# Performance work log

Hardware: AMD Instinct MI355X
Metric: run time of the kernel (lower is better)

Reference implementation:

```python
"""One inference step of a 4-layer YOCO-style hybrid decoder trunk (prompt group + sample group, same weights).

Layer pattern (DEPTH=4): [A, A, B, B]. Every layer is a macaron block:
  x += 0.5 * SwiGLU1(rmsnorm(x));  x += mixer(rmsnorm(x));  x += 0.5 * SwiGLU2(rmsnorm(x))
Mixer A: short gated convolution  y = W_out( B * conv3( C * U ) ),  [B|C|U] = h @ W_in (one combined projection).
Mixer B: sliding-window (128) grouped-query attention with learned per-head sinks, partial rotary
  (first quarter of head dims, theta 5e5) and QK RMS-norm. The K/V of both B layers is ONE shared
  K/V computed once from the residual stream after the last A layer (incl. its channel mixers).

Inputs:
  x_prompt   (BATCH, SEQ, D_MODEL)            positions 0..SEQ-1
  x_sample   (DEC_BATCH, DEC_SEQ, D_MODEL)    positions PAST_LEN..PAST_LEN+DEC_SEQ-1
  state_conv (N_A, DEC_BATCH, CONV_W-1, D_MODEL)  last 2 conv-input rows (C*U) per A layer
  cache_k    (DEC_BATCH, W_BUF, N_KV_HEADS, HEAD_DIM)  shared window K (normed, rotated), positions PAST_LEN-W_BUF..PAST_LEN-1
  cache_v    (DEC_BATCH, W_BUF, N_KV_HEADS, HEAD_DIM)  shared window V
  + weights.
Output tuple:
  (y_prompt (BATCH, SEQ, D_MODEL),
   y_sample (DEC_BATCH, DEC_SEQ, D_MODEL),
   new_state_conv_prompt (N_A, BATCH, CONV_W-1, D_MODEL),
   new_cache_k_prompt (BATCH, W_BUF, N_KV_HEADS, HEAD_DIM),
   new_cache_v_prompt (BATCH, W_BUF, N_KV_HEADS, HEAD_DIM),
   new_state_conv_sample (N_A, DEC_BATCH, CONV_W-1, D_MODEL),
   new_cache_k_sample (DEC_BATCH, W_BUF, N_KV_HEADS, HEAD_DIM),
   new_cache_v_sample (DEC_BATCH, W_BUF, N_KV_HEADS, HEAD_DIM))
"""
import math
import jax, jax.numpy as jnp
from jax import lax

D_MODEL = 1024
BATCH = 2
SEQ = 8192
DEPTH = 4
DEC_BATCH = 128
DEC_SEQ = 1
PAST_LEN = 8192

N_A = DEPTH // 2
N_B = DEPTH - N_A
CONV_W = 3
N_HEADS = 16
N_KV_HEADS = 4
HEAD_DIM = D_MODEL // N_HEADS
GROUP = N_HEADS // N_KV_HEADS
ROT_DIM = HEAD_DIM // 4
ROPE_THETA = 500000.0
WINDOW = 128
BLOCK = 128
D_FF = 2816
EPS = 1e-6
W_BUF = min(WINDOW, PAST_LEN)


def _rmsnorm(x, g):
    xf = x.astype(jnp.float32)
    y = xf * lax.rsqrt(jnp.mean(xf * xf, axis=-1, keepdims=True) + EPS)
    return (y * g.astype(jnp.float32)).astype(x.dtype)


def _swiglu(h, w_gate, w_up, w_down):
    return (jax.nn.silu(h @ w_gate) * (h @ w_up)) @ w_down


def _rope(x, pos):
    half = ROT_DIM // 2
    inv_freq = ROPE_THETA ** (-jnp.arange(0, ROT_DIM, 2, dtype=jnp.float32) / ROT_DIM)
    ang = pos.astype(jnp.float32)[:, None] * inv_freq[None, :]
    cos = jnp.cos(ang)[:, None, :]
    sin = jnp.sin(ang)[:, None, :]
    xr = x[..., :ROT_DIM].astype(jnp.float32)
    x1, x2 = xr[..., :half], xr[..., half:]
    rot = jnp.concatenate([x1 * cos - x2 * sin, x2 * cos + x1 * sin], axis=-1)
    return jnp.concatenate([rot.astype(x.dtype), x[..., ROT_DIM:]], axis=-1)


def _short_conv_mixer(h, conv_state, w_in, w_conv, w_out):
    S = h.shape[1]
    b, c, u = jnp.split(h @ w_in, 3, axis=-1)
    cu = c * u
    ext = jnp.concatenate([conv_state.astype(cu.dtype), cu], axis=1)
    conv = sum(w_conv[j] * ext[:, j:j + S] for j in range(CONV_W))
    y = (b * conv) @ w_out
    return y, ext[:, -(CONV_W - 1):]


def _shared_kv(x, pos, g_kv, w_kv, g_knorm):
    B, S, _ = x.shape
    kv = _rmsnorm(x, g_kv) @ w_kv
    k, v = jnp.split(kv, 2, axis=-1)
    k = k.reshape(B, S, N_KV_HEADS, HEAD_DIM)
    v = v.reshape(B, S, N_KV_HEADS, HEAD_DIM)
    k = _rope(_rmsnorm(k, g_knorm), pos)
    return k, v


def _queries(h, pos, w_q, g_qnorm):
    B, S, _ = h.shape
    q = (h @ w_q).reshape(B, S, N_HEADS, HEAD_DIM)
    return _rope(_rmsnorm(q, g_qnorm), pos)


def _sink_weights(s, valid, sinks):
    sk = sinks.astype(jnp.float32).reshape(N_KV_HEADS, GROUP)[:, :, None, None]
    s = jnp.where(valid, s, -jnp.inf)
    m = jnp.maximum(jnp.max(s, axis=-1, keepdims=True), sk)
    p = jnp.exp(s - m)
    return p / (jnp.sum(p, axis=-1, keepdims=True) + jnp.exp(sk - m))


def _banded_window_attention(q, k, v, sinks):
    B, S, _, _ = q.shape
    nblk = S // BLOCK
    qb = q.reshape(B, nblk, BLOCK, N_KV_HEADS, GROUP, HEAD_DIM)
    kb = k.reshape(B, nblk, BLOCK, N_KV_HEADS, HEAD_DIM)
    vb = v.reshape(B, nblk, BLOCK, N_KV_HEADS, HEAD_DIM)
    kk = jnp.concatenate([jnp.concatenate([jnp.zeros_like(kb[:, :1]), kb[:, :-1]], axis=1), kb], axis=2)
    vv = jnp.concatenate([jnp.concatenate([jnp.zeros_like(vb[:, :1]), vb[:, :-1]], axis=1), vb], axis=2)
    s = jnp.einsum('bnqhgd,bnshd->bnhgqs', qb, kk).astype(jnp.float32) * (1.0 / math.sqrt(HEAD_DIM))
    qi = jnp.arange(BLOCK)[:, None] + BLOCK
    kj = jnp.arange(2 * BLOCK)[None, :]
    rel = qi - kj
    band = (rel >= 0) & (rel < WINDOW)
    kpos = (jnp.arange(nblk)[:, None, None] - 1) * BLOCK + kj[None]
    valid = (band[None] & (kpos >= 0))[None, :, None, None]
    w = _sink_weights(s, valid, sinks)
    o = jnp.einsum('bnhgqs,bnshd->bnqhgd', w.astype(v.dtype), vv)
    return o.reshape(B, S, N_HEADS * HEAD_DIM)


def _cached_window_attention(q, k_new, v_new, cache_k, cache_v, sinks):
    Bd, Sd, _, _ = q.shape
    kk = jnp.concatenate([cache_k.astype(k_new.dtype), k_new], axis=1)
    vv = jnp.concatenate([cache_v.astype(v_new.dtype), v_new], axis=1)
    qg = q.reshape(Bd, Sd, N_KV_HEADS, GROUP, HEAD_DIM)
    s = jnp.einsum('bqhgd,bshd->bhgqs', qg, kk).astype(jnp.float32) * (1.0 / math.sqrt(HEAD_DIM))
    qpos = PAST_LEN + jnp.arange(Sd)
    kpos = jnp.concatenate([PAST_LEN - W_BUF + jnp.arange(W_BUF), PAST_LEN + jnp.arange(Sd)])
    rel = qpos[:, None] - kpos[None, :]
    valid = ((rel >= 0) & (rel < WINDOW))[None, None, None]
    w = _sink_weights(s, valid, sinks)
    o = jnp.einsum('bhgqs,bshd->bqhgd', w.astype(vv.dtype), vv)
    return o.reshape(Bd, Sd, N_HEADS * HEAD_DIM)


def _trunk(x, pos, conv_in, cache_k, cache_v,
           g_ffn1, w_ffn1_gate, w_ffn1_up, w_ffn1_down, g_mix,
           g_ffn2, w_ffn2_gate, w_ffn2_up, w_ffn2_down,
           w_in_a, conv_w, w_out_a, g_kv, w_kv, g_knorm,
           w_q, g_qnorm, sinks, w_o):
    new_conv = []
    k = v = None
    for i in range(DEPTH):
        if i == N_A:
            k, v = _shared_kv(x, pos, g_kv, w_kv, g_knorm)
        x = x + 0.5 * _swiglu(_rmsnorm(x, g_ffn1[i]), w_ffn1_gate[i], w_ffn1_up[i], w_ffn1_down[i])
        h = _rmsnorm(x, g_mix[i])
        if i < N_A:
            y, st = _short_conv_mixer(h, conv_in[i], w_in_a[i], conv_w[i], w_out_a[i])
            new_conv.append(st)
        else:
            j = i - N_A
            q = _queries(h, pos, w_q[j], g_qnorm[j])
            if cache_k is None:
                o = _banded_window_attention(q, k, v, sinks[j])
            else:
                o = _cached_window_attention(q, k, v, cache_k, cache_v, sinks[j])
            y = o @ w_o[j]
        x = x + y
        x = x + 0.5 * _swiglu(_rmsnorm(x, g_ffn2[i]), w_ffn2_gate[i], w_ffn2_up[i], w_ffn2_down[i])
    if cache_k is None:
        kb, vb = k[:, -W_BUF:], v[:, -W_BUF:]
    else:
        kb = jnp.concatenate([cache_k.astype(k.dtype), k], axis=1)[:, -W_BUF:]
        vb = jnp.concatenate([cache_v.astype(v.dtype), v], axis=1)[:, -W_BUF:]
    return x, jnp.stack(new_conv), kb, vb


def setup_inputs(seed: int = 0) -> dict:
    key = jax.random.key(seed)
    ks = jax.random.split(key, 24)

    def nrm(k, shape, scale):
        return jax.random.normal(k, shape, jnp.float32) * scale

    HKV = N_KV_HEADS * HEAD_DIM
    HQ = N_HEADS * HEAD_DIM
    return {
        "x_prompt": nrm(ks[0], (BATCH, SEQ, D_MODEL), 1.0),
        "x_sample": nrm(ks[1], (DEC_BATCH, DEC_SEQ, D_MODEL), 1.0),
        "state_conv": nrm(ks[2], (N_A, DEC_BATCH, CONV_W - 1, D_MODEL), 1.0),
        "cache_k": nrm(ks[3], (DEC_BATCH, W_BUF, N_KV_HEADS, HEAD_DIM), 1.0),
        "cache_v": nrm(ks[4], (DEC_BATCH, W_BUF, N_KV_HEADS, HEAD_DIM), 1.0),
        "g_ffn1": 1.0 + nrm(ks[5], (DEPTH, D_MODEL), 0.02),
        "w_ffn1_gate": nrm(ks[6], (DEPTH, D_MODEL, D_FF), D_MODEL ** -0.5),
        "w_ffn1_up": nrm(ks[7], (DEPTH, D_MODEL, D_FF), D_MODEL ** -0.5),
        "w_ffn1_down": nrm(ks[8], (DEPTH, D_FF, D_MODEL), D_FF ** -0.5),
        "g_mix": 1.0 + nrm(ks[9], (DEPTH, D_MODEL), 0.02),
        "g_ffn2": 1.0 + nrm(ks[10], (DEPTH, D_MODEL), 0.02),
        "w_ffn2_gate": nrm(ks[11], (DEPTH, D_MODEL, D_FF), D_MODEL ** -0.5),
        "w_ffn2_up": nrm(ks[12], (DEPTH, D_MODEL, D_FF), D_MODEL ** -0.5),
        "w_ffn2_down": nrm(ks[13], (DEPTH, D_FF, D_MODEL), D_FF ** -0.5),
        "w_in_a": nrm(ks[14], (N_A, D_MODEL, 3 * D_MODEL), D_MODEL ** -0.5),
        "conv_w": nrm(ks[15], (N_A, CONV_W, D_MODEL), CONV_W ** -0.5),
        "w_out_a": nrm(ks[16], (N_A, D_MODEL, D_MODEL), D_MODEL ** -0.5),
        "g_kv": 1.0 + nrm(ks[17], (D_MODEL,), 0.02),
        "w_kv": nrm(ks[18], (D_MODEL, 2 * HKV), D_MODEL ** -0.5),
        "g_knorm": 1.0 + nrm(ks[19], (HEAD_DIM,), 0.02),
        "w_q": nrm(ks[20], (N_B, D_MODEL, HQ), D_MODEL ** -0.5),
        "g_qnorm": 1.0 + nrm(ks[21], (N_B, HEAD_DIM), 0.02),
        "sinks": nrm(ks[22], (N_B, N_HEADS), 1.0),
        "w_o": nrm(ks[23], (N_B, HQ, D_MODEL), HQ ** -0.5),
    }


def reference(x_prompt, x_sample, state_conv, cache_k, cache_v,
              g_ffn1, w_ffn1_gate, w_ffn1_up, w_ffn1_down, g_mix,
              g_ffn2, w_ffn2_gate, w_ffn2_up, w_ffn2_down,
              w_in_a, conv_w, w_out_a, g_kv, w_kv, g_knorm,
              w_q, g_qnorm, sinks, w_o):
    weights = (g_ffn1, w_ffn1_gate, w_ffn1_up, w_ffn1_down, g_mix,
               g_ffn2, w_ffn2_gate, w_ffn2_up, w_ffn2_down,
               w_in_a, conv_w, w_out_a, g_kv, w_kv, g_knorm,
               w_q, g_qnorm, sinks, w_o)
    pos_p = jnp.arange(SEQ, dtype=jnp.int32)
    conv0 = jnp.zeros((N_A, x_prompt.shape[0], CONV_W - 1, D_MODEL), x_prompt.dtype)
    y_prompt, conv_p, k_p, v_p = _trunk(x_prompt, pos_p, conv0, None, None, *weights)
    pos_s = PAST_LEN + jnp.arange(x_sample.shape[1], dtype=jnp.int32)
    y_sample, conv_s, k_s, v_s = _trunk(x_sample, pos_s, state_conv, cache_k, cache_v, *weights)
    return (y_prompt, y_sample, conv_p, k_p, v_p, conv_s, k_s, v_s)
```

## Files before the change

### kernel.hip

```cpp
#include <hip/hip_runtime.h>
#include <hip/hip_cooperative_groups.h>
#include <cstdio>
#include <cstdint>
namespace cg = cooperative_groups;
#define N_LAUNCH_PER_PHASE 0
namespace pg8 {
#define PG8_LAS __attribute__((address_space(3)))
typedef unsigned short bf16_t;
typedef short bf16x8 __attribute__((ext_vector_type(8)));
typedef float f32x4 __attribute__((ext_vector_type(4)));
typedef unsigned u32x4 __attribute__((ext_vector_type(4)));
constexpr int BM = 256, BK = 64, HALF = 128, HTB = HALF * BK * 2  , STAGE_BYTES = 8 * HTB, NXCD = 8, WGM = 8;

__host__ __device__ __forceinline__ int lds_byte(int r, int c) { const int st = (r >> 4) * 2 + (c >> 5), rr = r & 15, cc = c & 31, ob = rr * 64 + cc * 2; return st * 1024 + (ob ^ (((ob >> 9) & 1) << 5)); }
__host__ __device__ __forceinline__ void stage_rc(int b, int& R, int& C) { const int st = b / 1024, sb = b % 1024, swz = sb ^ (((sb >> 9) & 1) << 5); R = (st >> 1) * 16 + swz / 64; C = (st & 1) * 32 + (swz % 64) / 2; }
__host__ __device__ __forceinline__ int perm32(int rho) { const int n = rho >> 4, i = rho & 15; return 8 * (i >> 2) + 4 * n + (i & 3); }

struct Unit { int pm, pn; };
struct Gemm { const bf16_t* A; const bf16_t* Bt; int M, N, K; };

struct StaticOrder {
    int nM, nN, nwg, G, c;
    __host__ __device__ void init(int M, int N, int G_, int c_) { nM = M / BM; nN = N / BM; nwg = nM * nN; G = G_; c = c_; }
    __host__ __device__ bool next(int i, Unit& u) const {
// ... 206 lines not shown
    }
    for (;;) {
        const bool has_next = S.next(ui + 1, nxt);
        const char* nA = has_next ? (const char*)g.A + (size_t)nxt.pm * tstep : cA; const char* nB = has_next ? (const char*)g.Bt + (size_t)nxt.pn * tstep : cB;
        for (int t = 0; t < nt; t += 2) {
            const bool last = (t == nt - 2);
            const char* a1 = cA + (size_t)(t + 1) * kstep;
            const char* a2 = last ? nA : cA + (size_t)(t + 2) * kstep; const char* b2 = last ? nB : cB + (size_t)(t + 2) * kstep;
            const char* a3 = a2 + kstep; const char* b3 = b2 + kstep;
            if (last && has_next) S.a_ready(nxt);
            if constexpr (SP2) {
            PG8_LDB(B0, 0, 0); PG8_LDB(B1, 0, 1); PG8_SCHED; PG8_LDA(At, 0, 0); PG8_STAGE(PG8_SA(1, 1), a1 + hstep, voffA);
            PG8_WAIT_V(8); PG8_WAIT_L(0); PG8_BAR; PG8_MMA(0, 0, At, B0); PG8_MMA(0, 1, At, B1); PG8_BAR; PG8_SCHED;
            PG8_LDA(At, 0, 1); PG8_STAGE(PG8_SB(0, 0), b2, voffB); PG8_STAGE(PG8_SB(0, 1), b2 + hstep, voffB); PG8_STAGE(PG8_SA(0, 0), a2, voffA);
            PG8_WAIT_V(8); PG8_WAIT_L(0); PG8_BAR; PG8_MMA(1, 0, At, B0); PG8_MMA(1, 1, At, B1); PG8_BAR; PG8_SCHED;
            PG8_LDB(B0, 1, 0); PG8_LDB(B1, 1, 1); PG8_SCHED; PG8_LDA(At, 1, 0); PG8_STAGE(PG8_SA(0, 1), a2 + hstep, voffA);
            PG8_WAIT_V(8); PG8_WAIT_L(0); PG8_BAR; PG8_MMA(0, 0, At, B0); PG8_MMA(0, 1, At, B1); PG8_BAR; PG8_SCHED;
            PG8_LDA(At, 1, 1); PG8_STAGE(PG8_SB(1, 0), b3, voffB); PG8_STAGE(PG8_SB(1, 1), b3 + hstep, voffB); PG8_STAGE(PG8_SA(1, 0), a3, voffA);
            PG8_WAIT_V(8); PG8_WAIT_L(0); PG8_BAR; PG8_MMA(1, 0, At, B0); PG8_MMA(1, 1, At, B1); PG8_BAR; PG8_SCHED;
            } else {
            PG8_LDB(B0, 0, 0); PG8_SCHED; PG8_LDA(At, 0, 0); PG8_STAGE(PG8_SA(1, 1), a1 + hstep, voffA);
            PG8_WAIT_L(8); PG8_BAR; PG8_WAIT_L(0); PG8_MMA(0, 0, At, B0); PG8_BAR; PG8_SCHED;
            PG8_LDB(B1, 0, 1); PG8_STAGE(PG8_SB(0, 0), b2, voffB);
            PG8_BAR; PG8_WAIT_L(0); PG8_MMA(0, 1, At, B1); PG8_BAR;
            PG8_LDA(At, 0, 1); PG8_STAGE(PG8_SA(0, 0), a2, voffA);
            PG8_BAR; PG8_WAIT_L(0); PG8_MMA(1, 0, At, B0); PG8_BAR; PG8_SCHED;
            PG8_STAGE(PG8_SB(0, 1), b2 + hstep, voffB);
            PG8_WAIT_V(6); PG8_BAR; PG8_MMA(1, 1, At, B1); PG8_BAR;
            PG8_LDB(B0, 1, 0); PG8_SCHED; PG8_LDA(At, 1, 0); PG8_STAGE(PG8_SA(0, 1), a2 + hstep, voffA);
            PG8_WAIT_L(8); PG8_BAR; PG8_WAIT_L(0); PG8_MMA(0, 0, At, B0); PG8_BAR; PG8_SCHED;
            PG8_LDB(B1, 1, 1); PG8_STAGE(PG8_SB(1, 0), b3, voffB);
            PG8_BAR; PG8_WAIT_L(0); PG8_MMA(0, 1, At, B1); PG8_BAR;
            PG8_LDA(At, 1, 1); PG8_STAGE(PG8_SA(1, 0), a3, voffA);
            PG8_BAR; PG8_WAIT_L(0); PG8_MMA(1, 0, At, B0); PG8_BAR; PG8_SCHED;
            PG8_STAGE(PG8_SB(1, 1), b3 + hstep, voffB);
            PG8_WAIT_V(6); PG8_BAR; PG8_MMA(1, 1, At, B1); PG8_BAR;
            }
        }
        if constexpr (ALIGN_EPI) { if (wr == 0) PG8_BAR; }
        if constexpr (!Epi::AFTER_DRAIN) { E(acc, cur, wr, wc, fr, fq); S.done(cur); }
        if (!has_next) break;
#pragma unroll
        for (int a = 0; a < 2; ++a)
#pragma unroll
            for (int b = 0; b < 2; ++b)
#pragma unroll
                for (int m = 0; m < 4; ++m)
#pragma unroll
                    for (int n = 0; n < 2; ++n) acc[a][b][m][n] = (f32x4){0.f, 0.f, 0.f, 0.f};
        cur = nxt; cA = nA; cB = nB; ++ui;
        if constexpr (ALIGN_EPI) { if (wr == 1) PG8_BAR; }
    }
    PG8_WAIT_V(0);
    if constexpr (!ALIGN_EPI) { if (wr == 0) PG8_BAR; }
    PG8_BAR;
    if constexpr (Epi::AFTER_DRAIN) { E.fused(acc, cur, wr, wc, fr, fq, lds, wid, lane); S.done(cur); }
#undef PG8_SA
#undef PG8_SB
#undef PG8_STAGE
#undef PG8_LDA
#undef PG8_LDB
#undef PG8_MMA
#undef PG8_WAIT_V
#undef PG8_WAIT_L
#undef PG8_BAR
#undef PG8_SCHED
}
}
#define LAS __attribute__((address_space(3)))
typedef unsigned short bf16;
typedef float f32x4 __attribute__((ext_vector_type(4)));
typedef unsigned u32x4 __attribute__((ext_vector_type(4)));
typedef unsigned u32x2 __attribute__((ext_vector_type(2)));
typedef short bf16x8 __attribute__((ext_vector_type(8)));
typedef short s16x4 __attribute__((ext_vector_type(4)));
#define LDS_WAIT() asm volatile("s_waitcnt lgkmcnt(0)" ::: "memory")

constexpr int D = 1024, FF = 2816, SEQ = 8192, MP = 16384, NSMP = 128, MR = 16512, MPAD = 16640;
constexpr int NWAVES = 8, NTHREADS = 512, LDS_BYTES = 147456;
#ifndef N_LAUNCH_PER_PHASE
#define N_LAUNCH_PER_PHASE 0
#endif
enum { I_XP = 0, I_XS, I_SCONV, I_CK, I_CV, I_GF1, I_W1G, I_W1U, I_W1D, I_GMIX, I_GF2, I_W2G, I_W2U, I_W2D, I_WINA, I_CONVW, I_WOUTA, I_GKV, I_WKV, I_GKN, I_WQ, I_GQN, I_SINKS, I_WO, N_IN };
constexpr size_t O_YP = 0, O_YS = 16777216, O_CONVP = 16908288, O_KP = 16916480, O_VP = 16982016, O_CONVS = 17047552, O_KS = 17571840, O_VS = 21766144, O_END = 25960448;
constexpr size_t MiB = 1u << 20;
constexpr size_t WS_SSQ = 0;
constexpr size_t SZ_WGU = (size_t)2 * FF * D * 2, SZ_WD = (size_t)D * FF * 2;
constexpr size_t WS_WGU = 1 * MiB;
constexpr size_t WS_WD = WS_WGU + 8 * SZ_WGU;
constexpr size_t WS_WIN = WS_WD + 8 * SZ_WD;
constexpr size_t WS_WOUT = WS_WIN + 2 * (size_t)3 * D * D * 2;
constexpr size_t WS_WKV = WS_WOUT + 2 * (size_t)D * D * 2;
constexpr size_t WS_WQ = WS_WKV + (size_t)512 * D * 2;
constexpr size_t WS_WO = WS_WQ + 2 * (size_t)D * D * 2;
constexpr size_t WS_XB = WS_WO + 2 * (size_t)D * D * 2;
constexpr size_t SZ_ACT = (size_t)MPAD * D * 2;
constexpr size_t WS_H = WS_XB + SZ_ACT;
constexpr size_t WS_KB = WS_H + (size_t)MPAD * FF * 2;
constexpr size_t WS_VT = WS_KB + (size_t)MP * 256 * 2;
constexpr size_t WS_END = WS_VT + (size_t)MP * 256 * 2;
static_assert(2 * SZ_ACT <= (size_t)MPAD * FF * 2, "overlays fit in H");

struct Args { const float* in[N_IN]; float* out; unsigned char* ws; int ph_lo, ph_hi; };
typedef const __attribute__((address_space(4))) Args* ArgsP;

__device__ __forceinline__ unsigned f2bf(float f) { unsigned u = __builtin_bit_cast(unsigned, f); return (u + 0x7fffu + ((u >> 16) & 1u)) >> 16; }
__device__ __forceinline__ unsigned pk2(float lo, float hi) { return f2bf(lo) | (f2bf(hi) << 16); }
__device__ __forceinline__ float bf2f(unsigned short b) { return __builtin_bit_cast(float, (unsigned)b << 16); }
__device__ __forceinline__ float bflo(unsigned w) { return __builtin_bit_cast(float, w << 16); }
__device__ __forceinline__ float bfhi(unsigned w) { return __builtin_bit_cast(float, w & 0xffff0000u); }
__device__ __forceinline__ float wave_sum(float v) {
#pragma unroll
    for (int o = 1; o < 64; o <<= 1) v += __shfl_xor(v, o);
    return v;
}
__device__ __forceinline__ float wave_max(float v) {
#pragma unroll
    for (int o = 1; o < 64; o <<= 1) v = fmaxf(v, __shfl_xor(v, o));
    return v;
}

__device__ __forceinline__ int rowmap(int mode, int n) {
    if (mode == 0) return n;
    if (mode == 1) return ((n >> 7) << 8) + (n & 127);
    if (mode == 2) return ((n >> 7) << 8) + 128 + (n & 127);
    if (mode == 3) {
        if (n < 1024) return 2048 + n;
        const int j = (n - 1024) & 1023; return ((j >> 7) << 8) + ((n >= 2048) ? 128 : 0) + (j & 127);
    }
    return (n & ~255) + (((n & 63) >> 5) << 7) + (((n >> 6) & 3) << 5) + (n & 31);
}
struct Job { const float* src; bf16* dst; const float* g; int K, N, mode; };
__device__ __forceinline__ Job get_job(ArgsP a, int j) {
    Job J; unsigned char* ws = a->ws;
    if (j < 24) {
        const int l = j / 6, r = j % 6, f = r / 3, t = r % 3;
        if (t < 2) { J.src = a->in[(f ? I_W2G : I_W1G) + t] + (size_t)l * D * FF; J.K = D; J.N = FF; J.dst = (bf16*)(ws + WS_WGU + (size_t)(2 * l + f) * SZ_WGU);
            J.g = a->in[f ? I_GF2 : I_GF1] + l * D; J.mode = 1 + t; }
        else { J.src = a->in[f ? I_W2D : I_W1D] + (size_t)l * FF * D; J.K = FF; J.N = D; J.dst = (bf16*)(ws + WS_WD + (size_t)(2 * l + f) * SZ_WD); J.g = nullptr; J.mode = 0; }
    } else if (j < 28) {
        const int i = (j - 24) >> 1, t = (j - 24) & 1;
        if (t == 0) { J.src = a->in[I_WINA] + (size_t)i * D * 3 * D; J.K = D; J.N = 3 * D; J.dst = (bf16*)(ws + WS_WIN + (size_t)i * 3 * D * D * 2); J.g = a->in[I_GMIX] + i * D; J.mode = 3; }
        else { J.src = a->in[I_WOUTA] + (size_t)i * D * D; J.K = D; J.N = D; J.dst = (bf16*)(ws + WS_WOUT + (size_t)i * D * D * 2); J.g = nullptr; J.mode = 0; }
    } else if (j == 28) {
        J.src = a->in[I_WKV]; J.K = D; J.N = 512; J.dst = (bf16*)(ws + WS_WKV); J.g = a->in[I_GKV]; J.mode = 4;
    } else {
        const int i = (j - 29) >> 1, t = (j - 29) & 1;
        if (t == 0) { J.src = a->in[I_WQ] + (size_t)i * D * D; J.K = D; J.N = D; J.dst = (bf16*)(ws + WS_WQ + (size_t)i * D * D * 2); J.g = a->in[I_GMIX] + (2 + i) * D; J.mode = 4; }
        else { J.src = a->in[I_WO] + (size_t)i * D * D; J.K = D; J.N = D; J.dst = (bf16*)(ws + WS_WO + (size_t)i * D * D * 2); J.g = nullptr; J.mode = 0; }
    }
    return J;
}
constexpr int NJOBS = 33;
__device__ __forceinline__ void transpose_item(const Job& J, LAS float* scr, int item, int lane) {
    const int nblk = J.N / 32, kb = item / nblk, nb = item % nblk, k0 = 64 * kb, n0 = 32 * nb;
#pragma unroll 8
    for (int i = 0; i < 32; ++i) { const int kk = 2 * i + (lane >> 5); float w = J.src[(size_t)(k0 + kk) * J.N + n0 + (lane & 31)]; if (J.g) w *= J.g[k0 + kk]; scr[kk * 33 + (lane & 31)] = w; }
    LDS_WAIT();
    const int c = lane & 7;
#pragma unroll
    for (int j = 0; j < 4; ++j) { const int n = (lane >> 3) + 8 * j; const LAS float* s = scr + (8 * c) * 33 + n;
        u32x4 o; o.x = pk2(s[0 * 33], s[1 * 33]); o.y = pk2(s[2 * 33], s[3 * 33]); o.z = pk2(s[4 * 33], s[5 * 33]); o.w = pk2(s[6 * 33], s[7 * 33]);
        *(u32x4*)(J.dst + (size_t)rowmap(J.mode, n0 + n) * J.K + k0 + 8 * c) = o; }
    LDS_WAIT();
}
__device__ __forceinline__ void prologue(ArgsP a, LAS unsigned char* lds, int gw, int ngw, int lane, int wave) {
    LAS float* scr = (LAS float*)(lds + wave * 16384);
    int base = 0;
    for (int j = 0; j < NJOBS; ++j) {
        const Job J = get_job(a, j); const int nitems = (J.K / 64) * (J.N / 32);
        int first = gw - (base % ngw); if (first < 0) first += ngw;
        for (int it = first; it < nitems; it += ngw) transpose_item(J, scr, it, lane);
        base += nitems;
    }
    float* X = a->out; bf16* XB = (bf16*)(a->ws + WS_XB); float* ssq = (float*)(a->ws + WS_SSQ);
    for (int m = gw; m < MPAD; m += ngw) {
        u32x2* o8 = (u32x2*)(XB + (size_t)m * D) + lane;
        if (m < MR) {
            const float* src = (m < MP) ? a->in[I_XP] + (size_t)m * D : a->in[I_XS] + (size_t)(m - MP) * D;
            const f32x4* xr = (const f32x4*)src + lane; f32x4* xo = (f32x4*)(X + (size_t)m * D) + lane; float s = 0.f;
#pragma unroll
            for (int j = 0; j < 4; ++j) { const f32x4 v = xr[64 * j]; xo[64 * j] = v; s += (v[0] * v[0] + v[1] * v[1]) + (v[2] * v[2] + v[3] * v[3]);
                u32x2 w; w.x = pk2(v[0], v[1]); w.y = pk2(v[2], v[3]); o8[64 * j] = w; }
            s = wave_sum(s); if (lane == 0) ssq[m] = s;
        } else {
#pragma unroll
            for (int j = 0; j < 4; ++j) o8[64 * j] = (u32x2){0u, 0u};
            if (lane == 0) ssq[m] = 0.f;
        }
    }
    const int gt = gw * 64 + lane, ngt = ngw * 64;
    for (int i = gt; i < 12 * MPAD; i += ngt) ssq[MPAD + i] = 0.f;
    for (int i = gt; i < 2 * NSMP * 127 * 64; i += ngt) {
        const int which = i / (NSMP * 127 * 64), r = i % (NSMP * 127 * 64), b = r / (127 * 64), q = r % (127 * 64), jrow = q >> 6, c4 = q & 63;
        const f32x4 v = *((const f32x4*)(a->in[which ? I_CV : I_CK] + ((size_t)b * 128 + jrow + 1) * 256) + c4);
        *((f32x4*)(a->out + (which ? O_VS : O_KS) + ((size_t)b * 128 + jrow) * 256) + c4) = v;
    }
}

__device__ __forceinline__ void unpack8(const u32x4 w, float (&f)[8]) { f[0] = bflo(w.x); f[1] = bfhi(w.x); f[2] = bflo(w.y); f[3] = bfhi(w.y); f[4] = bflo(w.z); f[5] = bfhi(w.z); f[6] = bflo(w.w); f[7] = bfhi(w.w); }
__device__ __forceinline__ void conv_phase(ArgsP a, int layer, int gt, int ngt) {
    const bf16* CU = (const bf16*)(a->ws + WS_H); bf16* BZ = (bf16*)(a->ws + WS_H + SZ_ACT);
    const float* cw = a->in[I_CONVW] + (size_t)layer * 3 * D; const float* st = a->in[I_SCONV] + (size_t)layer * NSMP * 2 * D;
    float* convp = a->out + O_CONVP + (size_t)layer * 2 * 2 * D; float* convs = a->out + O_CONVS + (size_t)layer * NSMP * 2 * D;
    for (int idx = gt; idx < MR * 128; idx += ngt) {
        const int row = idx >> 7, c8 = (idx & 127) * 8;
        float b[8], c2[8], c1[8], c0[8];
        unpack8(*(const u32x4*)(BZ + (size_t)row * D + c8), b); unpack8(*(const u32x4*)(CU + (size_t)row * D + c8), c2);
        if (row < MP) {
            const int t = row & 8191;
            if (t >= 1) unpack8(*(const u32x4*)(CU + (size_t)(row - 1) * D + c8), c1); else { for (int e = 0; e < 8; ++e) c1[e] = 0.f; }
            if (t >= 2) unpack8(*(const u32x4*)(CU + (size_t)(row - 2) * D + c8), c0); else { for (int e = 0; e < 8; ++e) c0[e] = 0.f; }
            if (t >= 8190) { float* o = convp + ((size_t)(row >> 13) * 2 + (t - 8190)) * D + c8; *(f32x4*)o = (f32x4){c2[0], c2[1], c2[2], c2[3]}; *(f32x4*)(o + 4) = (f32x4){c2[4], c2[5], c2[6], c2[7]}; }
        } else {
            const int bs = row - MP; const float* s0 = st + ((size_t)bs * 2) * D + c8;
            const f32x4 a0 = *(const f32x4*)s0, a1 = *(const f32x4*)(s0 + 4), b0 = *(const f32x4*)(s0 + D), b1 = *(const f32x4*)(s0 + D + 4);
#pragma unroll
            for (int e = 0; e < 4; ++e) { c0[e] = a0[e]; c0[4 + e] = a1[e]; c1[e] = b0[e]; c1[4 + e] = b1[e]; }
            float* o = convs + ((size_t)bs * 2) * D + c8;
            *(f32x4*)o = b0; *(f32x4*)(o + 4) = b1; *(f32x4*)(o + D) = (f32x4){c2[0], c2[1], c2[2], c2[3]}; *(f32x4*)(o + D + 4) = (f32x4){c2[4], c2[5], c2[6], c2[7]};
        }
        const f32x4 w0a = *(const f32x4*)(cw + c8), w0b = *(const f32x4*)(cw + c8 + 4), w1a = *(const f32x4*)(cw + D + c8), w1b = *(const f32x4*)(cw + D + c8 + 4), w2a = *(const f32x4*)(cw + 2 * D + c8), w2b = *(const f32x4*)(cw + 2 * D + c8 + 4);
        float z[8];
#pragma unroll
        for (int e = 0; e < 4; ++e) { z[e] = b[e] * (w0a[e] * c0[e] + w1a[e] * c1[e] + w2a[e] * c2[e]); z[4 + e] = b[4 + e] * (w0b[e] * c0[4 + e] + w1b[e] * c1[4 + e] + w2b[e] * c2[4 + e]); }
        u32x4 w; w.x = pk2(z[0], z[1]); w.y = pk2(z[2], z[3]); w.z = pk2(z[4], z[5]); w.w = pk2(z[6], z[7]);
        *(u32x4*)(BZ + (size_t)row * D + c8) = w;
    }
}

constexpr int KROW = 144, VROW = 560, KL_BYTES = 272 * KROW, VT_OFF = 40960, VT_BYTES = 64 * VROW, SMP_OFF = 81920;
static_assert(KL_BYTES <= VT_OFF && VT_OFF + VT_BYTES <= SMP_OFF, "attention LDS map");
__device__ __forceinline__ void attn_phase(ArgsP a, int j, LAS unsigned char* lds, int tid, int lane, int wave, int bid, int G) {
    const bf16* Qb = (const bf16*)(a->ws + WS_H); bf16* Ob = (bf16*)(a->ws + WS_H + SZ_ACT);
    const bf16* Kb = (const bf16*)(a->ws + WS_KB); const bf16* Vt = (const bf16*)(a->ws + WS_VT);
    const float* sinks = a->in[I_SINKS] + j * 16;
    const int fr = lane & 15, fq = lane >> 4;
    for (int unit = bid; unit < 512; unit += G) {
        const int b = unit >> 8, kvh = (unit >> 6) & 3, qblk = unit & 63, t0 = qblk * 128;
        __syncthreads();
        for (int c = tid; c < 272 * 8; c += NTHREADS) { const int row = c >> 3, ch = c & 7, t = t0 - 128 + row;
            u32x4 v = (u32x4){0u, 0u, 0u, 0u}; if (row < 256 && t >= 0) v = *(const u32x4*)(Kb + ((size_t)b * SEQ + t) * 256 + kvh * 64 + ch * 8);
            *(LAS u32x4*)(lds + row * KROW + ch * 16) = v; }
        for (int c = tid; c < 64 * 34; c += NTHREADS) { const int d = c / 34, ch = c % 34, t = t0 - 128 + ch * 8;
            u32x4 v = (u32x4){0u, 0u, 0u, 0u}; if (ch < 32 && t >= 0) v = *(const u32x4*)(Vt + ((size_t)(b * 4 + kvh) * 64 + d) * SEQ + t);
            *(LAS u32x4*)(lds + VT_OFF + d * VROW + ch * 16) = v; }
        __syncthreads();
        const int head = kvh * 4 + (wave >> 1); const float sink = sinks[head];
        for (int qt = 0; qt < 4; ++qt) {
            const int q0 = (wave & 1) * 64 + qt * 16, cb = q0 >> 4;
            const size_t grow = (size_t)b * SEQ + t0 + q0 + fr;
            const bf16x8 qf0 = *(const bf16x8*)(Qb + grow * D + head * 64 + fq * 8), qf1 = *(const bf16x8*)(Qb + grow * D + head * 64 + 32 + fq * 8);
            f32x4 s[10];
#pragma unroll
            for (int c = 0; c < 10; ++c) {
                const LAS unsigned char* kp = lds + (16 * (cb + c) + fr) * KROW + fq * 16;
                f32x4 acc = (f32x4){0.f, 0.f, 0.f, 0.f};
                acc = __builtin_amdgcn_mfma_f32_16x16x32_bf16(*(const LAS bf16x8*)kp, qf0, acc, 0, 0, 0);
                acc = __builtin_amdgcn_mfma_f32_16x16x32_bf16(*(const LAS bf16x8*)(kp + 64), qf1, acc, 0, 0, 0);
                s[c] = acc;
            }
            const int qi = q0 + fr; float mx = -INFINITY;
#pragma unroll
            for (int c = 0; c < 10; ++c)
#pragma unroll
                for (int i = 0; i < 4; ++i) { const int kj = 16 * (cb + c) + 4 * fq + i; const bool ok = (kj >= qi + 1) && (kj <= qi + 128) && (qblk > 0 || kj >= 128);
                    s[c][i] = ok ? s[c][i] : -INFINITY; mx = fmaxf(mx, s[c][i]); }
            mx = fmaxf(mx, __shfl_xor(mx, 16)); mx = fmaxf(mx, __shfl_xor(mx, 32)); mx = fmaxf(mx, sink);
            float sum = 0.f;
#pragma unroll
            for (int c = 0; c < 10; ++c)
#pragma unroll
                for (int i = 0; i < 4; ++i) { const float p = __expf(s[c][i] - mx); s[c][i] = p; sum += p; }
            sum += __shfl_xor(sum, 16); sum += __shfl_xor(sum, 32);
            const float inv = 1.0f / (sum + __expf(sink - mx));
            bf16x8 pb[5];
#pragma unroll
            for (int pp = 0; pp < 5; ++pp) { u32x4 w; w.x = pk2(s[2 * pp][0], s[2 * pp][1]); w.y = pk2(s[2 * pp][2], s[2 * pp][3]); w.z = pk2(s[2 * pp + 1][0], s[2 * pp + 1][1]); w.w = pk2(s[2 * pp + 1][2], s[2 * pp + 1][3]);
                pb[pp] = __builtin_bit_cast(bf16x8, w); }
#pragma unroll
            for (int dt = 0; dt < 4; ++dt) {
                f32x4 o = (f32x4){0.f, 0.f, 0.f, 0.f};
#pragma unroll
                for (int pp = 0; pp < 5; ++pp) {
                    const LAS unsigned char* vp = lds + VT_OFF + (16 * dt + fr) * VROW + (16 * (cb + 2 * pp) + 4 * fq) * 2;
                    const u32x2 lo = *(const LAS u32x2*)vp, hi = *(const LAS u32x2*)(vp + 32);
                    const u32x4 av = (u32x4){lo.x, lo.y, hi.x, hi.y};
                    o = __builtin_amdgcn_mfma_f32_16x16x32_bf16(__builtin_bit_cast(bf16x8, av), pb[pp], o, 0, 0, 0);
                }
                o = o * inv; u32x2 w; w.x = pk2(o[0], o[1]); w.y = pk2(o[2], o[3]);
                *(u32x2*)(Ob + grow * D + head * 64 + 16 * dt + 4 * fq) = w;
            }
        }
    }
    __syncthreads();
    LAS float* wq = (LAS float*)(lds + SMP_OFF + wave * 1024); LAS float* wsc = wq + 64;
    for (int task = bid * NWAVES + wave; task < NSMP * 16; task += G * NWAVES) {
        const int b = task >> 4, h = task & 15, kvh = h >> 2; const float sink = sinks[h];
        const size_t qoff = (size_t)(MP + b) * D + h * 64;
        wq[lane] = bf2f(Qb[qoff + lane]);
        LDS_WAIT();
        const int sub = lane >> 4, dq = lane & 15;
        const f32x4 q4 = *(const LAS f32x4*)(wq + 4 * dq);
        const float* ks = a->out + O_KS + (size_t)b * 128 * 256 + kvh * 64; const float* vs = a->out + O_VS + (size_t)b * 128 * 256 + kvh * 64;
        for (int it = 0; it < 32; ++it) { const int key = it * 4 + sub; const f32x4 k4 = *(const f32x4*)(ks + (size_t)key * 256 + 4 * dq);
            float p = (q4[0] * k4[0] + q4[1] * k4[1]) + (q4[2] * k4[2] + q4[3] * k4[3]);
            p += __shfl_xor(p, 1); p += __shfl_xor(p, 2); p += __shfl_xor(p, 4); p += __shfl_xor(p, 8);
            if (dq == 0) wsc[key] = p; }
        LDS_WAIT();
        const float s0 = wsc[lane], s1 = wsc[lane + 64];
        const float mx = fmaxf(wave_max(fmaxf(s0, s1)), sink);
        const float p0 = __expf(s0 - mx), p1 = __expf(s1 - mx);
        const float inv = 1.0f / (wave_sum(p0 + p1) + __expf(sink - mx));
        LDS_WAIT();
        wsc[lane] = p0; wsc[lane + 64] = p1;
        LDS_WAIT();
        float o = 0.f;
#pragma unroll 8
        for (int key = 0; key < 128; ++key) o += wsc[key] * vs[(size_t)key * 256 + lane];
        Ob[qoff + lane] = (bf16)f2bf(o * inv);
        LDS_WAIT();
    }
}
#define RLX_AGENT __ATOMIC_RELAXED, __HIP_MEMORY_SCOPE_AGENT
constexpr size_t WS_BAR = 896 * 1024;
constexpr int MISC_OFF = 131072 + 64;
#define XB_TMO      128
#define XB_XCNT(j)  (256  + 64 * (j))
#define XB_XSUB(j)  (1280 + 64 * (j))
#define XB_XGEN(j)  (2304 + 64 * (j))
#define XB_TOP      3328
#define XB_TOPGEN   3392
#define XCD_BAR_WORDS 3456
#define XB_SPIN_CAP (1u << 18)

__device__ __forceinline__ unsigned xb_ld(unsigned* p)              { return __hip_atomic_load(p, __ATOMIC_RELAXED, __HIP_MEMORY_SCOPE_AGENT); }
__device__ __forceinline__ unsigned xb_add(unsigned* p, unsigned v) { return __hip_atomic_fetch_add(p, v, __ATOMIC_RELAXED, __HIP_MEMORY_SCOPE_AGENT); }
__device__ __forceinline__ unsigned xb_xcc_id() { return (unsigned)__builtin_amdgcn_s_getreg((3 << 11) | 20) & 0xFu; }
#define XB_SPIN(cond, bar) do { unsigned _sp = 0; while (cond) { __builtin_amdgcn_s_sleep(1); \
    if ((++_sp & 255u) == 0u) { if (xb_ld(&(bar)[XB_TMO])) break; if (_sp > XB_SPIN_CAP) { atomicAdd(&(bar)[XB_TMO], 1u); break; } } } } while (0)

struct XcdBarrier {
    unsigned* bar; unsigned x;
    volatile LAS unsigned* st;
};

__device__ __forceinline__ XcdBarrier xcd_barrier_post(unsigned* bar, volatile LAS unsigned* st) {
    XcdBarrier b; b.bar = bar; b.x = xb_xcc_id(); b.st = st;
    if (threadIdx.x == 0) (void)xb_add(&bar[XB_XCNT(b.x)], 1u);
    return b;
}
__device__ __forceinline__ void xcd_barrier_complete(unsigned* bar, unsigned x, unsigned& nloc, unsigned& nx) {
    const unsigned G = gridDim.x * gridDim.y * gridDim.z;
    unsigned sum, cnt, mine, sp = 0u;
    for (;;) {
        sum = 0u; cnt = 0u; mine = 0u;
#pragma unroll
        for (unsigned j = 0; j < 16; ++j) { const unsigned c = xb_ld(&bar[XB_XCNT(j)]); sum += c; cnt += (c > 0u) ? 1u : 0u; mine = (j == x) ? c : mine; }
        if (sum == G) break;
        __builtin_amdgcn_s_sleep(1);
        if ((++sp & 255u) == 0u) { if (xb_ld(&bar[XB_TMO])) break; if (sp > XB_SPIN_CAP) { atomicAdd(&bar[XB_TMO], 1u); break; } }
    }
    nloc = mine > 0u ? mine : 1u; nx = cnt > 0u ? cnt : 1u;
}

__device__ __forceinline__ void xcd_barrier(const XcdBarrier& b) {
    asm volatile("s_waitcnt vmcnt(0)" ::: "memory");
    __syncthreads();
    if (threadIdx.x == 0) {
        unsigned* bar = b.bar;
        __builtin_amdgcn_s_waitcnt(0);
        unsigned nloc = b.st[0], nx = b.st[1];
        if (nloc == 0u) { xcd_barrier_complete(bar, b.x, nloc, nx); b.st[0] = nloc; b.st[1] = nx; }
        const unsigned old = xb_add(&bar[XB_XSUB(b.x)], 1u);
        const unsigned gen = old / nloc;
        if (old + 1u == (gen + 1u) * nloc) {
            __builtin_amdgcn_fence(__ATOMIC_RELEASE, "agent");
            asm volatile("s_waitcnt vmcnt(0)" ::: "memory");
            const unsigned og = xb_add(&bar[XB_TOP], 1u);
            const unsigned tg = og / nx;
            if (og + 1u == (tg + 1u) * nx) xb_add(&bar[XB_TOPGEN], 1u);
            else XB_SPIN(xb_ld(&bar[XB_TOPGEN]) == tg, bar);
            __builtin_amdgcn_fence(__ATOMIC_ACQUIRE, "agent");
            xb_add(&bar[XB_XGEN(b.x)], 1u);
            asm volatile("s_waitcnt vmcnt(0)" ::: "memory");
        } else {
            XB_SPIN(xb_ld(&bar[XB_XGEN(b.x)]) == gen, bar);
            __builtin_amdgcn_fence(__ATOMIC_ACQUIRE, "agent");
            asm volatile("s_waitcnt vmcnt(0)" ::: "memory");
        }
    }
    __syncthreads();
}

#ifndef KMASK
#define KMASK 511
#endif
constexpr int NSTEPS = 30;
template <class Epi>
__device__ __forceinline__ void run_gemm(int tid, int bid, int G, LAS unsigned char* lds, const bf16* A, const bf16* Bt, int M, int N, int K, const Epi& E) {
    pg8::Gemm g{A, Bt, M, N, K}; pg8::StaticOrder S; S.init(M, N, G, bid);
    pg8::gemm_phase<Epi, pg8::StaticOrder, true, true>(tid, lds, g, S, E);
}
template <class Epi>
__device__ __forceinline__ void sample_gemm(LAS unsigned char* lds, const bf16* A, const bf16* Bt, int N, int K, const Epi& E, int wg_first, int wg_count, int bid, int wave, int lane) {
    if (bid < wg_first) return;
    const int fr = lane & 15, fq = lane >> 4, ntasks = (N >> 8) * 32, kw = K >> 3;
    LAS float* part = (LAS float*)lds;
    for (int task = bid - wg_first; task < ntasks; task += wg_count) {
        const int rg = task & 7, wc = (task >> 3) & 3, pn = task >> 5;
        const bf16* ap = A + (size_t)(MP + 16 * rg + fr) * K + wave * kw + 8 * fq;
        const bf16* bp[2][2];
#pragma unroll
        for (int bj = 0; bj < 2; ++bj)
#pragma unroll
            for (int n = 0; n < 2; ++n) { const int wrow = pn * 256 + bj * 128 + wc * 32 + (Epi::PERM ? (8 * (fr >> 2) + 4 * n + (fr & 3)) : (16 * n + fr));
                bp[bj][n] = Bt + (size_t)wrow * K + wave * kw + 8 * fq; }
        f32x4 acc[2][2];
#pragma unroll
        for (int bj = 0; bj < 2; ++bj)
#pragma unroll
            for (int n = 0; n < 2; ++n) acc[bj][n] = (f32x4){0.f, 0.f, 0.f, 0.f};
#pragma unroll 4
        for (int k = 0; k < kw; k += 32) {
            const bf16x8 av = *(const bf16x8*)(ap + k);
#pragma unroll
            for (int bj = 0; bj < 2; ++bj)
#pragma unroll
                for (int n = 0; n < 2; ++n) acc[bj][n] = __builtin_amdgcn_mfma_f32_16x16x32_bf16(*(const bf16x8*)(bp[bj][n] + k), av, acc[bj][n], 0, 0, 0);
        }
#pragma unroll
        for (int bj = 0; bj < 2; ++bj)
#pragma unroll
            for (int n = 0; n < 2; ++n)
#pragma unroll
                for (int e = 0; e < 4; ++e) part[(wave * 16 + bj * 8 + n * 4 + e) * 64 + lane] = acc[bj][n][e];
        __syncthreads();
        if (wave == 0) {
            f32x4 v[2][2];
#pragma unroll
            for (int bj = 0; bj < 2; ++bj)
#pragma unroll
                for (int n = 0; n < 2; ++n)
#pragma unroll
                    for (int e = 0; e < 4; ++e) { float sacc = 0.f;
#pragma unroll
                        for (int w = 0; w < 8; ++w) sacc += part[(w * 16 + bj * 8 + n * 4 + e) * 64 + lane];
                        v[bj][n][e] = sacc; }
            E.row(MP + 16 * rg + fr, v, pn, wc, fr, fq);
        }
        __syncthreads();
    }
}
__global__ void __launch_bounds__(NTHREADS, 2) yoco_fwd(Args a) {
    extern __shared__ __attribute__((aligned(16))) unsigned char lds_raw[];
    LAS unsigned char* lds = (LAS unsigned char*)lds_raw;
    cg::grid_group grid = cg::this_grid();
    const int ph_hi = a.ph_hi;
    if (threadIdx.x < 64) ((volatile LAS unsigned*)(lds + 131072))[threadIdx.x] = 0u;
    __syncthreads();
    XcdBarrier bar; bar.bar = (unsigned*)(a.ws + WS_BAR); bar.x = 0; bar.st = (volatile LAS unsigned*)(lds + MISC_OFF);
    if (a.ph_lo > 0) bar = xcd_barrier_post((unsigned*)(a.ws + WS_BAR), (volatile LAS unsigned*)(lds + MISC_OFF));
    for (int s = a.ph_lo; s < ph_hi; ++s) {
        ArgsP ap = (ArgsP)__builtin_amdgcn_kernarg_segment_ptr(); asm volatile("" : "+s"(ap));
        int tid = threadIdx.x; asm volatile("" : "+v"(tid));
        int bid = blockIdx.x, G = gridDim.x; asm volatile("" : "+s"(bid), "+s"(G));
        const int lane = tid & 63, wave = __builtin_amdgcn_readfirstlane(tid >> 6);
        const int gw = bid * NWAVES + wave, ngw = G * NWAVES, gt = bid * NTHREADS + tid, ngt = G * NTHREADS;
        unsigned char* ws = ap->ws;
        float* ssq = (float*)(ws + WS_SSQ); float* X = ap->out; bf16* XB = (bf16*)(ws + WS_XB); bf16* H = (bf16*)(ws + WS_H);
        bf16* CUQ = (bf16*)(ws + WS_H); bf16* BZO = (bf16*)(ws + WS_H + SZ_ACT);
        int kind, l = 0, f = 0;
        if (s == 0) kind = 0;
        else if (s == 15) kind = 9;
        else { const int r = (s < 15) ? s - 1 : s - 2; l = r / 7; const int jj = r % 7;
            if (jj == 0) { kind = 1; f = 0; } else if (jj == 1) { kind = 2; f = 0; } else if (jj == 5) { kind = 1; f = 1; } else if (jj == 6) { kind = 2; f = 1; }
            else kind = (l < 2 ? 3 : 6) + (jj - 2); }
        if (kind == 0) { if (bid == 0) for (int i = tid; i < XCD_BAR_WORDS; i += NTHREADS) __hip_atomic_store((unsigned*)(ws + WS_BAR) + i, 0u, RLX_AGENT); }
        if (kind == 0 && (KMASK & 1)) prologue(ap, lds, gw, ngw, lane, wave);
        else if (kind == 1 && (KMASK & 2)) {
            pg8::EpiSwiGLU E{H, ssq + (size_t)(3 * l + 2 * f) * MPAD};
            const bf16* Bt = (const bf16*)(ws + WS_WGU + (size_t)(2 * l + f) * SZ_WGU);
            run_gemm(tid, bid, G, lds, XB, Bt, MP, 2 * FF, D, E);
            sample_gemm(lds, XB, Bt, 2 * FF, D, E, G / 2, G - G / 2, bid, wave, lane);
        } else if (kind == 2 && (KMASK & 4)) {
            pg8::EpiResid E{X, XB, ssq + (size_t)(3 * l + 2 * f + 1) * MPAD, 0.5f};
            const bf16* Bt = (const bf16*)(ws + WS_WD + (size_t)(2 * l + f) * SZ_WD);
            run_gemm(tid, bid, G, lds, H, Bt, MP, D, FF, E);
            sample_gemm(lds, H, Bt, D, FF, E, 0, G, bid, wave, lane);
        } else if (kind == 3 && (KMASK & 8)) {
            pg8::EpiInProj E{CUQ, BZO, ssq + (size_t)(3 * l + 1) * MPAD};
            const bf16* Bt = (const bf16*)(ws + WS_WIN + (size_t)l * 3 * D * D * 2);
            run_gemm(tid, bid, G, lds, XB, Bt, MP, 3 * D, D, E);
            sample_gemm(lds, XB, Bt, 3 * D, D, E, 0, G, bid, wave, lane);
        } else if (kind == 4 && (KMASK & 16)) conv_phase(ap, l, gt, ngt);
        else if ((kind == 5 || kind == 8) && (KMASK & 32)) {
            pg8::EpiResid E{X, XB, ssq + (size_t)(3 * l + 2) * MPAD, 1.0f};
            const bf16* Bt = (kind == 5) ? (const bf16*)(ws + WS_WOUT + (size_t)l * D * D * 2) : (const bf16*)(ws + WS_WO + (size_t)(l - 2) * D * D * 2);
            run_gemm(tid, bid, G, lds, BZO, Bt, MP, D, D, E);
            sample_gemm(lds, BZO, Bt, D, D, E, 0, G, bid, wave, lane);
        } else if (kind == 6 && (KMASK & 64)) {
            pg8::EpiQ E{CUQ, ssq + (size_t)(3 * l + 1) * MPAD, ap->in[I_GQN] + (l - 2) * 64};
            const bf16* Bt = (const bf16*)(ws + WS_WQ + (size_t)(l - 2) * D * D * 2);
            run_gemm(tid, bid, G, lds, XB, Bt, MP, D, D, E);
            sample_gemm(lds, XB, Bt, D, D, E, 0, G, bid, wave, lane);
        } else if (kind == 7 && (KMASK & 128)) attn_phase(ap, l - 2, lds, tid, lane, wave, bid, G);
        else if (kind == 9 && (KMASK & 256)) {
            pg8::EpiKV E{(bf16*)(ws + WS_KB), (bf16*)(ws + WS_VT), ssq + (size_t)6 * MPAD, ap->in[I_GKN], ap->out + O_KP, ap->out + O_VP, ap->out + O_KS, ap->out + O_VS};
            run_gemm(tid, bid, G, lds, XB, (const bf16*)(ws + WS_WKV), MP, 512, D, E);
            sample_gemm(lds, XB, (const bf16*)(ws + WS_WKV), 512, D, E, G / 2, G - G / 2, bid, wave, lane);
        }
        if (s + 1 < ph_hi) { if (s == 0) { grid.sync(); bar = xcd_barrier_post((unsigned*)(ws + WS_BAR), (volatile LAS unsigned*)(lds + MISC_OFF)); } else xcd_barrier(bar); }
    }
}

extern "C" void kernel_launch(void* const* d_in, const int* in_sizes, int n_in, void* d_out, int out_size, void* d_ws, size_t ws_size, hipStream_t stream) {
    static int grid = 0;
    if (grid == 0) {
        if (n_in != N_IN || (size_t)out_size != O_END || ws_size < WS_END) { fprintf(stderr, "kernel_launch: unexpected shapes: n_in %d out %d ws %zu (need %zu)\n", n_in, out_size, ws_size, (size_t)WS_END); grid = -1; return; }
        int dev = 0, cus = 0, per_cu = 0;
        hipGetDevice(&dev); hipDeviceGetAttribute(&cus, hipDeviceAttributeMultiprocessorCount, dev);
        if (hipFuncSetAttribute((const void*)yoco_fwd, hipFuncAttributeMaxDynamicSharedMemorySize, LDS_BYTES) != hipSuccess) { fprintf(stderr, "kernel_launch: hipFuncSetAttribute failed\n"); grid = -1; return; }
        if (hipOccupancyMaxActiveBlocksPerMultiprocessor(&per_cu, (const void*)yoco_fwd, NTHREADS, LDS_BYTES) != hipSuccess || per_cu < 1) { fprintf(stderr, "kernel_launch: occupancy query says %d\n", per_cu); per_cu = 1; }
        (void)hipGetLastError();
        grid = cus * 1;
    }
    if (grid < 0) return;
    Args a{};
    for (int i = 0; i < N_IN; ++i) a.in[i] = (const float*)d_in[i];
    a.out = (float*)d_out; a.ws = (unsigned char*)d_ws;
#if N_LAUNCH_PER_PHASE
    for (int s = 0; s < NSTEPS; ++s) { a.ph_lo = s; a.ph_hi = s + 1; hipLaunchKernelGGL(yoco_fwd, dim3(grid), dim3(NTHREADS), LDS_BYTES, stream, a); }
#else
    a.ph_lo = 0; a.ph_hi = NSTEPS;
    void* args[] = {&a};
    hipError_t e = hipLaunchCooperativeKernel((const void*)yoco_fwd, dim3(grid), dim3(NTHREADS), args, LDS_BYTES, stream);
    if (e != hipSuccess) fprintf(stderr, "kernel_launch: cooperative launch failed: %s (grid %d)\n", hipGetErrorString(e), grid);
#endif
}
```

Before: 3.748 ms.

## Rewrite weight transpose prologue to use registers instead of LDS; add phase-duplication probe

The prologue's weight transpose/bf16 conversion is restructured so each lane loads a 32-row column strip into registers with nontemporal loads and writes packed bf16 rows directly, dropping the LDS scratch round-trip and its waits. The item tiling changes from 64x32 to 32x64 blocks. A DUPMASK-controlled mechanism that can rerun a phase kind is also added for timing experiments; it is disabled by default. The register version uses more VGPRs and strided per-lane global loads, which may reduce coalescing efficiency.

```diff
diff --git a/kernel.hip b/kernel.hip
--- a/kernel.hip
+++ b/kernel.hip
@@ -382,25 +382,27 @@
     return J;
 }
 constexpr int NJOBS = 33;
-__device__ __forceinline__ void transpose_item(const Job& J, LAS float* scr, int item, int lane) {
-    const int nblk = J.N / 32, kb = item / nblk, nb = item % nblk, k0 = 64 * kb, n0 = 32 * nb;
-#pragma unroll 8
-    for (int i = 0; i < 32; ++i) { const int kk = 2 * i + (lane >> 5); float w = J.src[(size_t)(k0 + kk) * J.N + n0 + (lane & 31)]; if (J.g) w *= J.g[k0 + kk]; scr[kk * 33 + (lane & 31)] = w; }
-    LDS_WAIT();
-    const int c = lane & 7;
-#pragma unroll
-    for (int j = 0; j < 4; ++j) { const int n = (lane >> 3) + 8 * j; const LAS float* s = scr + (8 * c) * 33 + n;
-        u32x4 o; o.x = pk2(s[0 * 33], s[1 * 33]); o.y = pk2(s[2 * 33], s[3 * 33]); o.z = pk2(s[4 * 33], s[5 * 33]); o.w = pk2(s[6 * 33], s[7 * 33]);
-        *(u32x4*)(J.dst + (size_t)rowmap(J.mode, n0 + n) * J.K + k0 + 8 * c) = o; }
-    LDS_WAIT();
+__device__ __forceinline__ void transpose_item(const Job& J, int item, int lane) {
+    const int nn = J.N >> 6, kb = item / nn, nb = item - kb * nn, k0 = kb * 32, n = nb * 64 + lane;
+    const float* src = J.src + (size_t)k0 * J.N + n;
+    float w[32];
+#pragma unroll
+    for (int j = 0; j < 32; ++j) w[j] = __builtin_nontemporal_load(src + (size_t)j * J.N);
+    if (J.g) {
+#pragma unroll
+        for (int j = 0; j < 32; ++j) w[j] *= J.g[k0 + j];
+    }
+    bf16* dst = J.dst + (size_t)rowmap(J.mode, n) * J.K + k0;
+#pragma unroll
+    for (int c = 0; c < 4; ++c) { u32x4 o; o.x = pk2(w[8 * c], w[8 * c + 1]); o.y = pk2(w[8 * c + 2], w[8 * c + 3]); o.z = pk2(w[8 * c + 4], w[8 * c + 5]); o.w = pk2(w[8 * c + 6], w[8 * c + 7]);
+        *(u32x4*)(dst + 8 * c) = o; }
 }
 __device__ __forceinline__ void prologue(ArgsP a, LAS unsigned char* lds, int gw, int ngw, int lane, int wave) {
-    LAS float* scr = (LAS float*)(lds + wave * 16384);
     int base = 0;
     for (int j = 0; j < NJOBS; ++j) {
-        const Job J = get_job(a, j); const int nitems = (J.K / 64) * (J.N / 32);
+        const Job J = get_job(a, j); const int nitems = (J.K / 32) * (J.N / 64);
         int first = gw - (base % ngw); if (first < 0) first += ngw;
-        for (int it = first; it < nitems; it += ngw) transpose_item(J, scr, it, lane);
+        for (int it = first; it < nitems; it += ngw) transpose_item(J, it, lane);
         base += nitems;
     }
     float* X = a->out; bf16* XB = (bf16*)(a->ws + WS_XB); float* ssq = (float*)(a->ws + WS_SSQ);
@@ -626,6 +628,9 @@
 #ifndef KMASK
 #define KMASK 511
 #endif
+#ifndef DUPMASK
+#define DUPMASK 0
+#endif
 constexpr int NSTEPS = 30;
 template <class Epi>
 __device__ __forceinline__ void run_gemm(int tid, int bid, int G, LAS unsigned char* lds, const bf16* A, const bf16* Bt, int M, int N, int K, const Epi& E) {
@@ -691,7 +696,8 @@
     __syncthreads();
     XcdBarrier bar; bar.bar = (unsigned*)(a.ws + WS_BAR); bar.x = 0; bar.st = (volatile LAS unsigned*)(lds + MISC_OFF);
     if (a.ph_lo > 0) bar = xcd_barrier_post((unsigned*)(a.ws + WS_BAR), (volatile LAS unsigned*)(lds + MISC_OFF));
-    for (int s = a.ph_lo; s < ph_hi; ++s) {
+    int rep = 0; bool posted = a.ph_lo > 0;
+    for (int s = a.ph_lo; s < ph_hi; ) {
         ArgsP ap = (ArgsP)__builtin_amdgcn_kernarg_segment_ptr(); asm volatile("" : "+s"(ap));
         int tid = threadIdx.x; asm volatile("" : "+v"(tid));
         int bid = blockIdx.x, G = gridDim.x; asm volatile("" : "+s"(bid), "+s"(G));
@@ -706,7 +712,7 @@
         else { const int r = (s < 15) ? s - 1 : s - 2; l = r / 7; const int jj = r % 7;
             if (jj == 0) { kind = 1; f = 0; } else if (jj == 1) { kind = 2; f = 0; } else if (jj == 5) { kind = 1; f = 1; } else if (jj == 6) { kind = 2; f = 1; }
             else kind = (l < 2 ? 3 : 6) + (jj - 2); }
-        if (kind == 0) { if (bid == 0) for (int i = tid; i < XCD_BAR_WORDS; i += NTHREADS) __hip_atomic_store((unsigned*)(ws + WS_BAR) + i, 0u, RLX_AGENT); }
+        if (kind == 0 && rep == 0) { if (bid == 0) for (int i = tid; i < XCD_BAR_WORDS; i += NTHREADS) __hip_atomic_store((unsigned*)(ws + WS_BAR) + i, 0u, RLX_AGENT); }
         if (kind == 0 && (KMASK & 1)) prologue(ap, lds, gw, ngw, lane, wave);
         else if (kind == 1 && (KMASK & 2)) {
             pg8::EpiSwiGLU E{H, ssq + (size_t)(3 * l + 2 * f) * MPAD};
@@ -740,7 +746,12 @@
             run_gemm(tid, bid, G, lds, XB, (const bf16*)(ws + WS_WKV), MP, 512, D, E);
             sample_gemm(lds, XB, (const bf16*)(ws + WS_WKV), 512, D, E, G / 2, G - G / 2, bid, wave, lane);
         }
-        if (s + 1 < ph_hi) { if (s == 0) { grid.sync(); bar = xcd_barrier_post((unsigned*)(ws + WS_BAR), (volatile LAS unsigned*)(lds + MISC_OFF)); } else xcd_barrier(bar); }
+        const bool again = ((DUPMASK >> kind) & 1) && rep == 0;
+        if (again || s + 1 < ph_hi) {
+            if (!posted) { grid.sync(); bar = xcd_barrier_post((unsigned*)(ws + WS_BAR), (volatile LAS unsigned*)(lds + MISC_OFF)); posted = true; }
+            else xcd_barrier(bar);
+        }
+        if (again) rep = 1; else { rep = 0; ++s; }
     }
 }
 
```

Result: faster. 3.526 ms (-5.9%).
